# Kernel optimization log

Measured on AMD Instinct MI355X. Metric: run time of the kernel, lower is better.

Reference implementation:

```python
"""Hybrid decoder trunk: DEPTH layers with Hymba-style parallel head groups.

Each layer:
  xn = RMSNorm(h)
  one combined input projection xn @ w_in, columns partitioned into
    [q | k | v | forget logits]  -> forgetting-attention head group (8 heads x 128)
    [u | v]                      -> chunked causal spatial-gating MLP head group (4 heads x 128)
    [pool channels]              -> multi-scale causal pooling head group (4 groups x 128)
  concat(head-group outputs) @ w_out added to the residual
  h += SwiGLU(RMSNorm(h))
  h += (p[i] @ w_ple_proj) * sigmoid(RMSNorm(h) @ w_ple_gate)   (per-layer input embedding)

Inputs:  x (BATCH, SEQ, D_MODEL), p (DEPTH, BATCH, SEQ, 256), per-layer weights stacked on a leading DEPTH axis.
Output:  (BATCH, SEQ, D_MODEL)
"""
import jax, jax.numpy as jnp
from jax import lax

D_MODEL = 2048
BATCH = 4
SEQ = 2048
DEPTH = 4

D_MIX = D_MODEL
HEAD_DIM = 128
ATTN_WIDTH = D_MIX // 2
N_ATTN_HEADS = ATTN_WIDTH // HEAD_DIM
GMLP_WIDTH = D_MIX // 4
N_GMLP_HEADS = 4
GMLP_HEAD_DIM = GMLP_WIDTH // N_GMLP_HEADS
POOL_WIDTH = D_MIX - ATTN_WIDTH - GMLP_WIDTH
N_POOL_GROUPS = 4
POOL_GROUP_DIM = POOL_WIDTH // N_POOL_GROUPS
POOL_WINDOWS = (2, 4, 8, 16)
CHUNK = 128
Q_BLOCK = 128
D_PLE = 256
D_FF = -(-8 * D_MODEL // (3 * 256)) * 256
EPS = 1e-6

D_PROJ = 3 * ATTN_WIDTH + N_ATTN_HEADS + 2 * GMLP_WIDTH + POOL_WIDTH
SPLIT_POINTS = (
    ATTN_WIDTH,
    2 * ATTN_WIDTH,
    3 * ATTN_WIDTH,
    3 * ATTN_WIDTH + N_ATTN_HEADS,
    3 * ATTN_WIDTH + N_ATTN_HEADS + GMLP_WIDTH,
    3 * ATTN_WIDTH + N_ATTN_HEADS + 2 * GMLP_WIDTH,
)


def rms_norm(x, gain):
    xf = x.astype(jnp.float32)
    y = xf * lax.rsqrt(jnp.mean(xf * xf, axis=-1, keepdims=True) + EPS)
    return (y * gain.astype(jnp.float32)).astype(x.dtype)


def fox_attention(q, k, v, log_f):
    """Forgetting attention. q,k,v: (B,S,H,Dh); log_f: (B,S,H) float32.
    logit[t,s] = q_t.k_s / sqrt(Dh) + sum_{s<j<=t} log f_j, causal. Returns (B,S,H*Dh)."""
    B, S, H, Dh = q.shape
    nb = S // Q_BLOCK
    c = jnp.cumsum(log_f, axis=1)
    q_blocks = q.reshape(B, nb, Q_BLOCK, H, Dh).transpose(1, 0, 3, 2, 4)
    cq_blocks = c.reshape(B, nb, Q_BLOCK, H).transpose(1, 0, 3, 2)
    pos_blocks = jnp.arange(S, dtype=jnp.int32).reshape(nb, Q_BLOCK)
    kh = k.transpose(0, 2, 1, 3)
    vh = v.transpose(0, 2, 1, 3)
    ck = c.transpose(0, 2, 1)
    kpos = jnp.arange(S, dtype=jnp.int32)
    scale = Dh ** -0.5

    def one_block(args):
        q_blk, cq_blk, qpos = args
        s = jnp.einsum('bhqd,bhkd->bhqk', q_blk, kh, preferred_element_type=jnp.float32) * scale
        s = s + (cq_blk[..., :, None] - ck[:, :, None, :])
        s = jnp.where(qpos[:, None] >= kpos[None, :], s, -jnp.inf)
        w = jax.nn.softmax(s, axis=-1)
        return jnp.einsum('bhqk,bhkd->bhqd', w.astype(vh.dtype), vh)

    out = lax.map(one_block, (q_blocks, cq_blocks, pos_blocks))
    return out.transpose(1, 0, 3, 2, 4).reshape(B, S, H * Dh)


def gmlp_mixer(u, v, v_gain, w_s, b_s):
    """Chunked causal spatial gating: u * (W_s v + b) within 128-position chunks.
    u,v: (B,S,GMLP_WIDTH); v_gain: (G,Dg); w_s: (G,CHUNK,CHUNK); b_s: (G,CHUNK)."""
    B, S, _ = u.shape
    nc = S // CHUNK
    u = jax.nn.gelu(u)
    v = jax.nn.gelu(v).reshape(B, S, N_GMLP_HEADS, GMLP_HEAD_DIM)
    v = rms_norm(v, v_gain).reshape(B, nc, CHUNK, N_GMLP_HEADS, GMLP_HEAD_DIM)
    w = w_s * jnp.tril(jnp.ones((CHUNK, CHUNK), w_s.dtype))[None]
    mixed = jnp.einsum('gts,bnsgc->bntgc', w, v) + b_s.T[None, None, :, :, None]
    return u * mixed.reshape(B, S, GMLP_WIDTH)


def pool_mixer(xp, w_pool, scale):
    """Multi-scale causal pooling: per channel group g, trailing mean over POOL_WINDOWS[g]
    positions minus the token, then per-group linear map and per-channel scale.
    xp: (B,S,POOL_WIDTH); w_pool: (G,Dp,Dp); scale: (POOL_WIDTH,)."""
    B, S, _ = xp.shape
    x4 = xp.reshape(B, S, N_POOL_GROUPS, POOL_GROUP_DIM)
    cs = jnp.cumsum(x4.astype(jnp.float32), axis=1)
    cpad = jnp.concatenate([jnp.zeros((B, 1, N_POOL_GROUPS, POOL_GROUP_DIM), jnp.float32), cs], axis=1)
    t = jnp.arange(S, dtype=jnp.int32)[:, None]
    win = jnp.asarray(POOL_WINDOWS, dtype=jnp.int32)[None, :]
    lo = jnp.maximum(t + 1 - win, 0)
    cnt = (t + 1 - lo).astype(jnp.float32)
    g_idx = jnp.arange(N_POOL_GROUPS, dtype=jnp.int32)[None, :]
    window_sum = cs - cpad[:, lo, g_idx, :]
    d = (window_sum / cnt[None, :, :, None] - x4.astype(jnp.float32)).astype(xp.dtype)
    y = jnp.einsum('bsgc,gcd->bsgd', d, w_pool)
    return y.reshape(B, S, POOL_WIDTH) * scale


def setup_inputs(seed: int = 0) -> dict:
    key = jax.random.key(seed)
    ks = jax.random.split(key, 20)
    f32 = jnp.float32

    def nrm(k, shape, s):
        return jax.random.normal(k, shape, f32) * s

    def gain(k, shape):
        return 1.0 + 0.05 * jax.random.normal(k, shape, f32)

    return {
        "x": jax.random.normal(ks[0], (BATCH, SEQ, D_MODEL), f32),
        "p": jax.random.normal(ks[1], (DEPTH, BATCH, SEQ, D_PLE), f32),
        "norm_mix": gain(ks[2], (DEPTH, D_MODEL)),
        "w_in": nrm(ks[3], (DEPTH, D_MODEL, D_PROJ), D_MODEL ** -0.5),
        "q_norm": gain(ks[4], (DEPTH, HEAD_DIM)),
        "k_norm": gain(ks[5], (DEPTH, HEAD_DIM)),
        "forget_bias": 3.0 + 0.5 * jax.random.normal(ks[6], (DEPTH, N_ATTN_HEADS), f32),
        "gmlp_v_norm": gain(ks[7], (DEPTH, N_GMLP_HEADS, GMLP_HEAD_DIM)),
        "gmlp_w_s": nrm(ks[8], (DEPTH, N_GMLP_HEADS, CHUNK, CHUNK), CHUNK ** -0.5),
        "gmlp_b_s": 1.0 + 0.1 * jax.random.normal(ks[9], (DEPTH, N_GMLP_HEADS, CHUNK), f32),
        "pool_w": nrm(ks[10], (DEPTH, N_POOL_GROUPS, POOL_GROUP_DIM, POOL_GROUP_DIM), POOL_GROUP_DIM ** -0.5),
        "pool_scale": 1.0 + 0.1 * jax.random.normal(ks[11], (DEPTH, POOL_WIDTH), f32),
        "w_out": nrm(ks[12], (DEPTH, D_MIX, D_MODEL), D_MIX ** -0.5),
        "norm_ffn": gain(ks[13], (DEPTH, D_MODEL)),
        "w_ffn_gate": nrm(ks[14], (DEPTH, D_MODEL, D_FF), D_MODEL ** -0.5),
        "w_ffn_up": nrm(ks[15], (DEPTH, D_MODEL, D_FF), D_MODEL ** -0.5),
        "w_ffn_down": nrm(ks[16], (DEPTH, D_FF, D_MODEL), D_FF ** -0.5),
        "norm_ple": gain(ks[17], (DEPTH, D_MODEL)),
        "w_ple_gate": nrm(ks[18], (DEPTH, D_MODEL, D_MODEL), D_MODEL ** -0.5),
        "w_ple_proj": nrm(ks[19], (DEPTH, D_PLE, D_MODEL), D_PLE ** -0.5),
    }


def reference(x, p, norm_mix, w_in, q_norm, k_norm, forget_bias, gmlp_v_norm, gmlp_w_s, gmlp_b_s,
              pool_w, pool_scale, w_out, norm_ffn, w_ffn_gate, w_ffn_up, w_ffn_down,
              norm_ple, w_ple_gate, w_ple_proj):
    B, S, _ = x.shape
    h = x
    for i in range(DEPTH):
        xn = rms_norm(h, norm_mix[i])
        proj = xn @ w_in[i]
        q, k, v, f_logit, gu, gv, xp = jnp.split(proj, SPLIT_POINTS, axis=-1)
        q = rms_norm(q.reshape(B, S, N_ATTN_HEADS, HEAD_DIM), q_norm[i])
        k = rms_norm(k.reshape(B, S, N_ATTN_HEADS, HEAD_DIM), k_norm[i])
        v = v.reshape(B, S, N_ATTN_HEADS, HEAD_DIM)
        log_f = jax.nn.log_sigmoid((f_logit + forget_bias[i]).astype(jnp.float32))
        y_attn = fox_attention(q, k, v, log_f)
        y_gmlp = gmlp_mixer(gu, gv, gmlp_v_norm[i], gmlp_w_s[i], gmlp_b_s[i])
        y_pool = pool_mixer(xp, pool_w[i], pool_scale[i])
        mix = jnp.concatenate([y_attn, y_gmlp, y_pool], axis=-1)
        h = h + mix @ w_out[i]
        xn = rms_norm(h, norm_ffn[i])
        h = h + (jax.nn.silu(xn @ w_ffn_gate[i]) * (xn @ w_ffn_up[i])) @ w_ffn_down[i]
        gate = jax.nn.sigmoid(rms_norm(h, norm_ple[i]) @ w_ple_gate[i])
        h = h + (p[i] @ w_ple_proj[i]) * gate
    return h
```

## Files before the change

### kernel.hip

```cpp
#include <hip/hip_runtime.h>
#include <hip/hip_cooperative_groups.h>
#include <cstdio>
#include <cstdint>
namespace cg = cooperative_groups;
#ifndef REP_PRO
#define REP_PRO 1
#define REP_A 1
#define REP_C 1
#define REP_ATT 1
#define REP_F 1
#define REP_N 1
#define REP_SYNC 1
#endif
namespace pg8 {
#define PG8_LAS __attribute__((address_space(3)))
typedef unsigned short bf16_t;
typedef short bf16x8 __attribute__((ext_vector_type(8)));
typedef float f32x4 __attribute__((ext_vector_type(4)));
typedef unsigned u32x4 __attribute__((ext_vector_type(4)));
constexpr int BM = 256, BK = 64, HALF = 128, HTB = HALF * BK * 2  , STAGE_BYTES = 8 * HTB, NXCD = 8, WGM = 8;

__host__ __device__ __forceinline__ int lds_byte(int r, int c) { const int st = (r >> 4) * 2 + (c >> 5), rr = r & 15, cc = c & 31, ob = rr * 64 + cc * 2; return st * 1024 + (ob ^ (((ob >> 9) & 1) << 5)); }
__host__ __device__ __forceinline__ void stage_rc(int b, int& R, int& C) { const int st = b / 1024, sb = b % 1024, swz = sb ^ (((sb >> 9) & 1) << 5); R = (st >> 1) * 16 + swz / 64; C = (st & 1) * 32 + (swz % 64) / 2; }
__host__ __device__ __forceinline__ int perm32(int rho) { const int n = rho >> 4, i = rho & 15; return 8 * (i >> 2) + 4 * n + (i & 3); }
// ... 204 lines not shown
#pragma unroll
        for (int a = 0; a < 2; ++a)
#pragma unroll
            for (int b = 0; b < 2; ++b)
#pragma unroll
                for (int m = 0; m < 4; ++m)
#pragma unroll
                    for (int n = 0; n < 2; ++n) acc[a][b][m][n] = (f32x4){0.f, 0.f, 0.f, 0.f};
        cur = nxt; cA = nA; cB = nB; ++ui;
        if constexpr (ALIGN_EPI) { if (wr == 1) PG8_BAR; }
    }
    PG8_WAIT_V(0);
    if constexpr (!ALIGN_EPI) { if (wr == 0) PG8_BAR; }
    PG8_BAR;
    if constexpr (Epi::AFTER_DRAIN) { E.fused(acc, cur, wr, wc, fr, fq, lds, wid, lane); S.done(cur); }
#undef PG8_SA
#undef PG8_SB
#undef PG8_STAGE
#undef PG8_LDA
#undef PG8_LDB
#undef PG8_MMA
#undef PG8_WAIT_V
#undef PG8_WAIT_L
#undef PG8_BAR
#undef PG8_SCHED
}
}

constexpr int M = 8192, DM = 2048, SEQ = 2048, NPROJ = 4608, DPROJ_SRC = 4616, DFF = 5632, NGU = 11264, DPLE = 256, DEPTH = 4;
constexpr size_t SZ_WIN = (size_t)NPROJ * DM * 2, SZ_WOUT = (size_t)DM * DM * 2, SZ_WGU = (size_t)NGU * DM * 2, SZ_WDN = (size_t)DM * DFF * 2, SZ_WPG = SZ_WOUT, SZ_WPP = (size_t)DM * DPLE * 2;
constexpr size_t OFF_WIN = 0, OFF_WOUT = OFF_WIN + SZ_WIN, OFF_WGU = OFF_WOUT + SZ_WOUT, OFF_WDN = OFF_WGU + SZ_WGU, OFF_WPG = OFF_WDN + SZ_WDN, OFF_WPP = OFF_WPG + SZ_WPG, SZ_LAYER = OFF_WPP + SZ_WPP;
constexpr size_t WS_W = 1u << 20, WS_XN = WS_W + DEPTH * SZ_LAYER, WS_PROJ = WS_XN + (size_t)M * DM * 2, WS_MIX = WS_PROJ + (size_t)M * NPROJ * 2, WS_ACT = WS_MIX + (size_t)M * DM * 2,
                 WS_PP = WS_ACT + (size_t)M * DFF * 2, WS_PBF = WS_PP + (size_t)M * DM * 2, WS_LOGF = WS_PBF + (size_t)DEPTH * M * DPLE * 2, WS_CUM = WS_LOGF + (size_t)M * 8 * 4, WS_END = WS_CUM + (size_t)M * 8 * 4;
constexpr int LDS_BYTES = 147456;
constexpr int XB_LDS_OFF = LDS_BYTES - 64;
constexpr size_t WS_BAR = 4096;
constexpr float EPS = 1e-6f;

typedef unsigned short bf16;
typedef unsigned v4u __attribute__((ext_vector_type(4)));
typedef unsigned v2u __attribute__((ext_vector_type(2)));
typedef float f32x4 __attribute__((ext_vector_type(4)));
#define LAS __attribute__((address_space(3)))
#define LDS_WAIT() asm volatile("s_waitcnt lgkmcnt(0)" ::: "memory")
#define OPAQUE_TID() int tid; { int t_ = threadIdx.x; asm volatile("" : "+v"(t_)); tid = t_; } const int lane = tid & 63, wave = __builtin_amdgcn_readfirstlane(tid >> 6); (void)lane; (void)wave

__device__ __forceinline__ unsigned f2bf(float f) { unsigned u = __builtin_bit_cast(unsigned, f); return (u + 0x7fffu + ((u >> 16) & 1u)) >> 16; }
__device__ __forceinline__ unsigned pk2(float lo, float hi) { return f2bf(lo) | (f2bf(hi) << 16); }
__device__ __forceinline__ float bflo(unsigned w) { return __uint_as_float(w << 16); }
__device__ __forceinline__ float bfhi(unsigned w) { return __uint_as_float(w & 0xffff0000u); }
__device__ __forceinline__ float bf2f(bf16 v) { return __uint_as_float((unsigned)v << 16); }
__device__ __forceinline__ float wave_sum(float v) {
#pragma unroll
    for (int o = 1; o < 64; o <<= 1) v += __shfl_xor(v, o);
    return v;
}
__device__ __forceinline__ float gelu_tanh(float x) { const float y2 = 1.5957691216057308f * (x + 0.044715f * x * x * x); return x / (1.0f + __expf(-y2)); }
__device__ __forceinline__ float log_sigmoid(float x) { return fminf(x, 0.f) - __logf(1.0f + __expf(-fabsf(x))); }

__device__ __forceinline__ unsigned char* opq_ptr(unsigned char* p) { asm volatile("" : "+s"(p)); return p; }
struct Args { const float* in[20]; float* out; unsigned char* ws; };
enum { I_X = 0, I_P, I_NORM_MIX, I_W_IN, I_Q_NORM, I_K_NORM, I_FBIAS, I_GV_NORM, I_G_WS, I_G_BS, I_POOL_W, I_POOL_SCALE, I_W_OUT, I_NORM_FFN, I_W_GATE, I_W_UP, I_W_DOWN, I_NORM_PLE, I_W_PG, I_W_PP };

struct TrItem { const float* src; bf16* dst; int ldw, K; };
__device__ __forceinline__ TrItem tr_decode(const Args& a, int it) {
    constexpr int I_IN = 16 * 36, I_OUT = 16 * 16, I_GU = 16 * 88, I_DN = 44 * 16, I_PG = 16 * 16, I_PPN = 2 * 16, I_L = I_IN + I_OUT + I_GU + I_DN + I_PG + I_PPN;
    const int L = it / I_L; int r = it - L * I_L;
    unsigned char* wl = a.ws + WS_W + (size_t)L * SZ_LAYER;
    TrItem t;
    if (r < I_IN) { const int kb = r / 36, nb = r - kb * 36, n0 = nb * 128, c0 = n0 < 3072 ? n0 : n0 + 8;
        t.ldw = DPROJ_SRC; t.K = DM; t.src = a.in[I_W_IN] + (size_t)L * DM * DPROJ_SRC + (size_t)kb * 128 * DPROJ_SRC + c0; t.dst = (bf16*)(wl + OFF_WIN) + (size_t)n0 * DM + kb * 128; }
    else if ((r -= I_IN) < I_OUT) { const int kb = r / 16, nb = r - kb * 16, n0 = nb * 128;
        t.ldw = DM; t.K = DM; t.src = a.in[I_W_OUT] + (size_t)L * DM * DM + (size_t)kb * 128 * DM + n0; t.dst = (bf16*)(wl + OFF_WOUT) + (size_t)n0 * DM + kb * 128; }
    else if ((r -= I_OUT) < I_GU) { const int kb = r / 88, nb = r - kb * 88, n0 = nb * 128, tt = nb >> 1, half = nb & 1;
        t.ldw = DFF; t.K = DM; t.src = (half ? a.in[I_W_UP] : a.in[I_W_GATE]) + (size_t)L * DM * DFF + (size_t)kb * 128 * DFF + tt * 128; t.dst = (bf16*)(wl + OFF_WGU) + (size_t)n0 * DM + kb * 128; }
    else if ((r -= I_GU) < I_DN) { const int kb = r / 16, nb = r - kb * 16, n0 = nb * 128;
        t.ldw = DM; t.K = DFF; t.src = a.in[I_W_DOWN] + (size_t)L * DFF * DM + (size_t)kb * 128 * DM + n0; t.dst = (bf16*)(wl + OFF_WDN) + (size_t)n0 * DFF + kb * 128; }
    else if ((r -= I_DN) < I_PG) { const int kb = r / 16, nb = r - kb * 16, n0 = nb * 128;
        t.ldw = DM; t.K = DM; t.src = a.in[I_W_PG] + (size_t)L * DM * DM + (size_t)kb * 128 * DM + n0; t.dst = (bf16*)(wl + OFF_WPG) + (size_t)n0 * DM + kb * 128; }
    else { r -= I_PG; const int kb = r / 16, nb = r - kb * 16, n0 = nb * 128;
        t.ldw = DM; t.K = DPLE; t.src = a.in[I_W_PP] + (size_t)L * DPLE * DM + (size_t)kb * 128 * DM + n0; t.dst = (bf16*)(wl + OFF_WPP) + (size_t)n0 * DPLE + kb * 128; }
    return t;
}
__device__ __forceinline__ void prologue_weights(const Args& a, LAS unsigned char* lds) {
    OPAQUE_TID();
    constexpr int NITEMS = DEPTH * (16 * 36 + 16 * 16 + 16 * 88 + 44 * 16 + 16 * 16 + 2 * 16);
    constexpr int RSB = 272;
    const int ng = tid & 31, kg = tid >> 5;
    const int orow = tid >> 4, och = tid & 15;
    f32x4 v[8];
    int it = blockIdx.x;
    TrItem cur;
    if (it < NITEMS) { cur = tr_decode(a, it);
#pragma unroll
        for (int r = 0; r < 8; ++r) v[r] = *(const f32x4*)(cur.src + (size_t)(8 * kg + r) * cur.ldw + 4 * ng); }
    while (it < NITEMS) {
#pragma unroll
        for (int j = 0; j < 4; ++j) { v4u o; o.x = pk2(v[0][j], v[1][j]); o.y = pk2(v[2][j], v[3][j]); o.z = pk2(v[4][j], v[5][j]); o.w = pk2(v[6][j], v[7][j]);
            *(LAS v4u*)(lds + (4 * ng + j) * RSB + 16 * kg) = o; }
        __syncthreads();
        const int nit = it + gridDim.x; const TrItem out = cur;
        if (nit < NITEMS) { cur = tr_decode(a, nit);
#pragma unroll
            for (int r = 0; r < 8; ++r) v[r] = *(const f32x4*)(cur.src + (size_t)(8 * kg + r) * cur.ldw + 4 * ng); }
#pragma unroll
        for (int j = 0; j < 4; ++j) { const int n = orow + 32 * j; const v4u o = *(const LAS v4u*)(lds + n * RSB + 16 * och);
            *(v4u*)(out.dst + (size_t)n * out.K + 8 * och) = o; }
        __syncthreads();
        it = nit;
    }
    { const size_t n8 = (size_t)DEPTH * M * DPLE / 8; const float* p = a.in[I_P]; bf16* pb = (bf16*)(a.ws + WS_PBF);
      for (size_t i = (size_t)blockIdx.x * 512 + tid; i < n8; i += (size_t)gridDim.x * 512) {
          const f32x4 x0 = *(const f32x4*)(p + i * 8), x1 = *(const f32x4*)(p + i * 8 + 4);
          v4u o; o.x = pk2(x0[0], x0[1]); o.y = pk2(x0[2], x0[3]); o.z = pk2(x1[0], x1[1]); o.w = pk2(x1[2], x1[3]);
          *(v4u*)(pb + i * 8) = o; } }
}

__device__ __forceinline__ void norm_phase(const float* h, const float* gain, bf16* xn, bool with_f, const float* win_l, const float* fbias, float* logf,
                                           unsigned char* lds) {
    OPAQUE_TID();
    float* wf = (float*)lds;
    if (with_f) {
        for (int c = tid; c < DM; c += 512) {
            const f32x4 x0 = *(const f32x4*)(win_l + (size_t)c * DPROJ_SRC + 3072), x1 = *(const f32x4*)(win_l + (size_t)c * DPROJ_SRC + 3076);
            wf[0 * DM + c] = x0[0]; wf[1 * DM + c] = x0[1]; wf[2 * DM + c] = x0[2]; wf[3 * DM + c] = x0[3];
            wf[4 * DM + c] = x1[0]; wf[5 * DM + c] = x1[1]; wf[6 * DM + c] = x1[2]; wf[7 * DM + c] = x1[3]; }
        __syncthreads();
    }
    const int gw = blockIdx.x * 8 + wave, NGW = gridDim.x * 8;
    f32x4 g[8];
#pragma unroll
    for (int j = 0; j < 8; ++j) g[j] = *(const f32x4*)(gain + 4 * lane + 256 * j);
    for (int row = gw; row < M; row += NGW) {
        const f32x4* xr = (const f32x4*)(h + (size_t)row * DM) + lane;
        f32x4 v[8]; float ss = 0.f;
#pragma unroll
        for (int j = 0; j < 8; ++j) { v[j] = xr[64 * j]; ss += (v[j][0] * v[j][0] + v[j][1] * v[j][1]) + (v[j][2] * v[j][2] + v[j][3] * v[j][3]); }
        ss = wave_sum(ss);
        const float rinv = 1.0f / sqrtf(ss * (1.0f / DM) + EPS);
        v2u* o8 = (v2u*)(xn + (size_t)row * DM) + lane;
#pragma unroll
        for (int j = 0; j < 8; ++j) { v[j] = v[j] * rinv * g[j]; v2u w; w.x = pk2(v[j][0], v[j][1]); w.y = pk2(v[j][2], v[j][3]); o8[64 * j] = w; }
        if (with_f) {
            float f[8];
#pragma unroll
            for (int hh = 0; hh < 8; ++hh) { float s = 0.f;
#pragma unroll
                for (int j = 0; j < 8; ++j) { const f32x4 w = *(const f32x4*)(wf + hh * DM + 4 * lane + 256 * j); s += (v[j][0] * w[0] + v[j][1] * w[1]) + (v[j][2] * w[2] + v[j][3] * w[3]); }
                f[hh] = wave_sum(s); asm volatile("" ::: "memory"); }
            float mine = f[0];
#pragma unroll
            for (int hh = 1; hh < 8; ++hh) mine = (lane == hh) ? f[hh] : mine;
            if (lane < 8) logf[(size_t)row * 8 + lane] = log_sigmoid(mine + fbias[lane]);
        }
    }
    if (with_f) __syncthreads();
}

__device__ __forceinline__ void post_phase(bf16* proj, const float* qg, const float* kg, const float* logf, float* cum) {
    OPAQUE_TID();
    const int gw = blockIdx.x * 8 + wave, NGW = gridDim.x * 8;
    const int d0 = 8 * (lane & 15);
    float gq[8], gk[8];
#pragma unroll
    for (int e = 0; e < 8; ++e) { gq[e] = qg[d0 + e]; gk[e] = kg[d0 + e]; }
    for (int row = gw; row < M; row += NGW) {
        v4u* pr = (v4u*)(proj + (size_t)row * NPROJ);
#pragma unroll
        for (int j = 0; j < 4; ++j) {
            const v4u w = pr[lane + 64 * j];
            float x[8] = {bflo(w.x), bfhi(w.x), bflo(w.y), bfhi(w.y), bflo(w.z), bfhi(w.z), bflo(w.w), bfhi(w.w)};
            float ss = 0.f;
#pragma unroll
            for (int e = 0; e < 8; ++e) ss += x[e] * x[e];
            ss += __shfl_xor(ss, 1); ss += __shfl_xor(ss, 2); ss += __shfl_xor(ss, 4); ss += __shfl_xor(ss, 8);
            const float rinv = 1.0f / sqrtf(ss * (1.0f / 128.0f) + EPS);
#pragma unroll
            for (int e = 0; e < 8; ++e) x[e] = x[e] * rinv * (j < 2 ? gq[e] : gk[e]);
            v4u o; o.x = pk2(x[0], x[1]); o.y = pk2(x[2], x[3]); o.z = pk2(x[4], x[5]); o.w = pk2(x[6], x[7]);
            pr[lane + 64 * j] = o;
        }
    }
    for (int bh = blockIdx.x; bh < 32; bh += gridDim.x) if (wave == 0) {
        const int b = bh >> 3, hh = bh & 7;
        float loc[32]; float run = 0.f;
#pragma unroll
        for (int i = 0; i < 32; ++i) { run += logf[((size_t)(b * SEQ + lane * 32 + i)) * 8 + hh]; loc[i] = run; }
        float inc = run;
#pragma unroll
        for (int o = 1; o < 64; o <<= 1) { const float t = __shfl_up(inc, o); if (lane >= o) inc += t; }
        const float excl = inc - run;
#pragma unroll
        for (int i = 0; i < 32; ++i) cum[(size_t)bh * SEQ + lane * 32 + i] = excl + loc[i];
    }
}

#define XB_TMO      128
#define XB_XCNT(j)  (256  + 64 * (j))
#define XB_XSUB(j)  (1280 + 64 * (j))
#define XB_XGEN(j)  (2304 + 64 * (j))
#define XB_TOP      3328
#define XB_TOPGEN   3392
#define XCD_BAR_WORDS 3456
#define XB_SPIN_CAP (1u << 18)

__device__ __forceinline__ unsigned xb_ld(unsigned* p)              { return __hip_atomic_load(p, __ATOMIC_RELAXED, __HIP_MEMORY_SCOPE_AGENT); }
__device__ __forceinline__ unsigned xb_add(unsigned* p, unsigned v) { return __hip_atomic_fetch_add(p, v, __ATOMIC_RELAXED, __HIP_MEMORY_SCOPE_AGENT); }
__device__ __forceinline__ unsigned xb_xcc_id() { return (unsigned)__builtin_amdgcn_s_getreg((3 << 11) | 20) & 0xFu; }
#define XB_SPIN(cond, bar) do { unsigned _sp = 0; while (cond) { __builtin_amdgcn_s_sleep(1); \
    if ((++_sp & 255u) == 0u) { if (xb_ld(&(bar)[XB_TMO])) break; if (_sp > XB_SPIN_CAP) { atomicAdd(&(bar)[XB_TMO], 1u); break; } } } } while (0)

struct XcdBarrier {
    unsigned* bar; unsigned x;
    volatile LAS unsigned* st;
};

__device__ __forceinline__ XcdBarrier xcd_barrier_post(unsigned* bar, volatile LAS unsigned* st) {
    XcdBarrier b; b.bar = bar; b.x = xb_xcc_id(); b.st = st;
    if (threadIdx.x == 0) (void)xb_add(&bar[XB_XCNT(b.x)], 1u);
    return b;
}
__device__ __forceinline__ void xcd_barrier_complete(unsigned* bar, unsigned x, unsigned& nloc, unsigned& nx) {
    const unsigned G = gridDim.x * gridDim.y * gridDim.z;
    unsigned sum, cnt, mine, sp = 0u;
    for (;;) {
        sum = 0u; cnt = 0u; mine = 0u;
#pragma unroll
        for (unsigned j = 0; j < 16; ++j) { const unsigned c = xb_ld(&bar[XB_XCNT(j)]); sum += c; cnt += (c > 0u) ? 1u : 0u; mine = (j == x) ? c : mine; }
        if (sum == G) break;
        __builtin_amdgcn_s_sleep(1);
        if ((++sp & 255u) == 0u) { if (xb_ld(&bar[XB_TMO])) break; if (sp > XB_SPIN_CAP) { atomicAdd(&bar[XB_TMO], 1u); break; } }
    }
    nloc = mine > 0u ? mine : 1u; nx = cnt > 0u ? cnt : 1u;
}

__device__ __forceinline__ void xcd_barrier(const XcdBarrier& b) {
    asm volatile("s_waitcnt vmcnt(0)" ::: "memory");
    __syncthreads();
    if (threadIdx.x == 0) {
        unsigned* bar = b.bar;
        __builtin_amdgcn_s_waitcnt(0);
        unsigned nloc = b.st[0], nx = b.st[1];
        if (nloc == 0u) { xcd_barrier_complete(bar, b.x, nloc, nx); b.st[0] = nloc; b.st[1] = nx; }
        const unsigned old = xb_add(&bar[XB_XSUB(b.x)], 1u);
        const unsigned gen = old / nloc;
        if (old + 1u == (gen + 1u) * nloc) {
            __builtin_amdgcn_fence(__ATOMIC_RELEASE, "agent");
            asm volatile("s_waitcnt vmcnt(0)" ::: "memory");
            const unsigned og = xb_add(&bar[XB_TOP], 1u);
            const unsigned tg = og / nx;
            if (og + 1u == (tg + 1u) * nx) xb_add(&bar[XB_TOPGEN], 1u);
            else XB_SPIN(xb_ld(&bar[XB_TOPGEN]) == tg, bar);
            __builtin_amdgcn_fence(__ATOMIC_ACQUIRE, "agent");
            xb_add(&bar[XB_XGEN(b.x)], 1u);
            asm volatile("s_waitcnt vmcnt(0)" ::: "memory");
        } else {
            XB_SPIN(xb_ld(&bar[XB_XGEN(b.x)]) == gen, bar);
            __builtin_amdgcn_fence(__ATOMIC_ACQUIRE, "agent");
            asm volatile("s_waitcnt vmcnt(0)" ::: "memory");
        }
    }
    __syncthreads();
}


typedef short mm_bf16x8 __attribute__((ext_vector_type(8)));
constexpr int MXS = 136;

__device__ __forceinline__ void gmlp_mfma(const bf16* proj, const float* vgain, const float* wsp, const float* bs, bf16* mix, unsigned char* lds_) {
    bf16* Wl = (bf16*)lds_;
    bf16* Vt = (bf16*)lds_ + 128 * MXS;
    for (int item = blockIdx.x; item < 256; item += gridDim.x) {
        OPAQUE_TID();
        const int g = item & 3, n = (item >> 2) & 15, b = item >> 6;
        const size_t row0 = (size_t)b * SEQ + n * 128;
        { const float* wg = wsp + (size_t)g * 128 * 128;
#pragma unroll 4
          for (int i = 0; i < 8; ++i) { const int e = (i * 512 + tid) * 4, t = e >> 7, s = e & 127;
              const f32x4 w = *(const f32x4*)(wg + e);
              v2u o; o.x = pk2(s <= t ? w[0] : 0.f, s + 1 <= t ? w[1] : 0.f); o.y = pk2(s + 2 <= t ? w[2] : 0.f, s + 3 <= t ? w[3] : 0.f);
              *(v2u*)(Wl + t * MXS + s) = o; } }
        for (int i = 0; i < 16; ++i) { const int s = wave * 16 + i;
            const unsigned w = *(const unsigned*)(proj + (row0 + s) * NPROJ + 3584 + g * 128 + 2 * lane);
            const float v0 = gelu_tanh(bflo(w)), v1 = gelu_tanh(bfhi(w));
            const float ss = wave_sum(v0 * v0 + v1 * v1); const float rinv = 1.0f / sqrtf(ss * (1.0f / 128.0f) + EPS);
            Vt[(2 * lane) * MXS + s] = (bf16)f2bf(v0 * rinv * vgain[g * 128 + 2 * lane]); Vt[(2 * lane + 1) * MXS + s] = (bf16)f2bf(v1 * rinv * vgain[g * 128 + 2 * lane + 1]); }
        __syncthreads();
        { const int fr = lane & 15, fq = lane >> 4;
          f32x4 acc[8];
#pragma unroll
          for (int cb = 0; cb < 8; ++cb) acc[cb] = (f32x4){0.f, 0.f, 0.f, 0.f};
          const int nkc = (16 * (wave + 1) + 31) >> 5;
          for (int kc = 0; kc < nkc; ++kc) {
              const mm_bf16x8 af = *(const mm_bf16x8*)(Wl + (16 * wave + fr) * MXS + kc * 32 + fq * 8);
#pragma unroll
              for (int cb = 0; cb < 8; ++cb) { const mm_bf16x8 bf = *(const mm_bf16x8*)(Vt + (16 * cb + fr) * MXS + kc * 32 + fq * 8);
                  acc[cb] = __builtin_amdgcn_mfma_f32_16x16x32_bf16(bf, af, acc[cb], 0, 0, 0); } }
          const int t = 16 * wave + fr; const float bt = bs[g * 128 + t];
#pragma unroll
          for (int cb = 0; cb < 8; ++cb) { const int c = 16 * cb + 4 * fq;
              const v2u uw = *(const v2u*)(proj + (row0 + t) * NPROJ + 3072 + g * 128 + c);
              v2u o; o.x = pk2(gelu_tanh(bflo(uw.x)) * (acc[cb][0] + bt), gelu_tanh(bfhi(uw.x)) * (acc[cb][1] + bt));
              o.y = pk2(gelu_tanh(bflo(uw.y)) * (acc[cb][2] + bt), gelu_tanh(bfhi(uw.y)) * (acc[cb][3] + bt));
              *(v2u*)(mix + (row0 + t) * DM + 1024 + g * 128 + c) = o; } }
        __syncthreads();
    }
}

__device__ __forceinline__ void pool_mfma(const bf16* proj, const float* pw, const float* pscale, bf16* mix, unsigned char* lds_) {
    bf16* Wt = (bf16*)lds_;
    bf16* Dl = (bf16*)lds_ + 128 * MXS;
    for (int item = blockIdx.x; item < 256; item += gridDim.x) {
        OPAQUE_TID();
        const int g = item & 3, tb = item >> 2; const size_t row0 = (size_t)tb * 128; const int sbase = (tb * 128) % SEQ;
        const int win = 2 << g;
        { const float* wg = pw + (size_t)g * 128 * 128;
#pragma unroll 4
          for (int i = 0; i < 8; ++i) { const int e = (i * 512 + tid) * 4, c = e >> 7, dd = e & 127;
              const f32x4 w = *(const f32x4*)(wg + e);
              Wt[(dd + 0) * MXS + c] = (bf16)f2bf(w[0]); Wt[(dd + 1) * MXS + c] = (bf16)f2bf(w[1]); Wt[(dd + 2) * MXS + c] = (bf16)f2bf(w[2]); Wt[(dd + 3) * MXS + c] = (bf16)f2bf(w[3]); } }
        { const int r0 = wave * 16; const bf16* xp = proj + 4096 + g * 128 + 2 * lane;
          float x0[31], x1[31];
#pragma unroll
          for (int k = 0; k < 31; ++k) { const int r = r0 - 15 + k; unsigned w = 0u;
              if (sbase + r >= 0) w = *(const unsigned*)(xp + (size_t)((long)row0 + r) * NPROJ);
              x0[k] = bflo(w); x1[k] = bfhi(w); }
#pragma unroll
          for (int i = 0; i < 16; ++i) { const int k = i + 15, s = sbase + r0 + i;
              float s0 = 0.f, s1 = 0.f;
#pragma unroll
              for (int j = 0; j < 16; ++j) { if (j < win) { s0 += x0[k - j]; s1 += x1[k - j]; } }
              const int cnt = (s + 1 < win) ? (s + 1) : win; const float ic = 1.0f / (float)cnt;
              *(unsigned*)(Dl + (r0 + i) * MXS + 2 * lane) = pk2(s0 * ic - x0[k], s1 * ic - x1[k]); } }
        __syncthreads();
        { const int fr = lane & 15, fq = lane >> 4;
          f32x4 acc[8];
#pragma unroll
          for (int db = 0; db < 8; ++db) acc[db] = (f32x4){0.f, 0.f, 0.f, 0.f};
#pragma unroll
          for (int kc = 0; kc < 4; ++kc) {
              const mm_bf16x8 af = *(const mm_bf16x8*)(Dl + (16 * wave + fr) * MXS + kc * 32 + fq * 8);
#pragma unroll
              for (int db = 0; db < 8; ++db) { const mm_bf16x8 bf = *(const mm_bf16x8*)(Wt + (16 * db + fr) * MXS + kc * 32 + fq * 8);
                  acc[db] = __builtin_amdgcn_mfma_f32_16x16x32_bf16(bf, af, acc[db], 0, 0, 0); } }
          const int s = 16 * wave + fr;
#pragma unroll
          for (int db = 0; db < 8; ++db) { const int dd = 16 * db + 4 * fq; const f32x4 sc = *(const f32x4*)(pscale + g * 128 + dd);
              v2u o; o.x = pk2(acc[db][0] * sc[0], acc[db][1] * sc[1]); o.y = pk2(acc[db][2] * sc[2], acc[db][3] * sc[3]);
              *(v2u*)(mix + (row0 + s) * DM + 1536 + g * 128 + dd) = o; } }
        __syncthreads();
    }
}

namespace fa {
constexpr int D = 128;
constexpr float THR = 8.f;
constexpr bool WSKIP = false;
constexpr int KVP = 4608, QP = 4608, OP = 2048;
constexpr float SCALE = 0.08838834764831845f;
constexpr int NW = 8, QBLK = 32, KVBLK = 64, QB = NW * QBLK;
constexpr int SHM_V = KVBLK * D * 2, SHM_K = KVBLK * D * 2;
constexpr int BIAS_OFF = 2 * SHM_V + 2 * SHM_K + NW * 64 * 4;
constexpr int Q_OFF = BIAS_OFF + 2048 * 4;
constexpr int FA_LDS_BYTES = Q_OFF + 8 * 8192;

typedef short bf16x8 __attribute__((ext_vector_type(8)));
typedef short s16x4 __attribute__((ext_vector_type(4)));
typedef float f32x16 __attribute__((ext_vector_type(16)));
typedef float f32x4 __attribute__((ext_vector_type(4)));
typedef unsigned u32x4 __attribute__((ext_vector_type(4)));
template <class A, class Bt> struct same_t { static constexpr bool v = false; };
template <class A> struct same_t<A, A> { static constexpr bool v = true; };

#define KSWZ(row, colB) ((row) * 256 + ((colB) ^ (((row) & 7) << 4)))
#define SBAR() __builtin_amdgcn_sched_barrier(0)
__device__ __forceinline__ int v_st(int k, int c) { const int kk = (k & ~0xC) | ((k & 4) << 1) | ((k & 8) >> 1); return ((kk >> 3) * 4 + (c >> 5)) * 512 + ((kk & 7) * 32 + (c & 31)) * 2; }
__device__ __forceinline__ int v_rd_base(int lane) { return ((lane & 3) << 3) | (((lane >> 2) & 3) << 6) | (((lane >> 4) & 1) << 5) | (((lane >> 5) & 1) << 8); }
constexpr int v_rd_off(int d0, int ks, int half) { return d0 * 512 + ks * 4096 + half * 2048; }
__device__ __forceinline__ int crow(int r, int hi) { return (r & 3) + 8 * (r >> 2) + 4 * hi; }
__device__ __forceinline__ unsigned cvtpk(float lo, float hi) {
    unsigned r; asm volatile("v_cvt_pk_bf16_f32 %0, %1, %2" : "=v"(r) : "v"(lo), "v"(hi)); return r;
}
__device__ __forceinline__ bf16x8 pack8(f32x4 a, f32x4 b) {
    u32x4 w = {cvtpk(a[0], a[1]), cvtpk(a[2], a[3]), cvtpk(b[0], b[1]), cvtpk(b[2], b[3])};
    return *reinterpret_cast<bf16x8*>(&w);
}
template <class T> __device__ __forceinline__ bf16x8 load8(const T* p) {
    if constexpr (same_t<T, float>::v) { return pack8(*(const f32x4*)p, *(const f32x4*)(p + 4)); }
    else { return *reinterpret_cast<const bf16x8*>(p); }
}
__device__ __forceinline__ void mask_tile(f32x16& p0, f32x16& p1, int dq, unsigned W) {
    const float NEG = -__builtin_inff();
#pragma unroll
    for (int r = 0; r < 16; ++r) {
        const int c = (r & 3) + 8 * (r >> 2);
// ... 152 lines not shown
#pragma unroll
        for (int e = 8; e < 16; ++e) S.tq[e] = *(const f32x4*)QROW(e); SBAR(); }
#undef QROW
    pv_tile<0, SK>(o, vb0, pa0, pa1, pa2, pa3, ACT(even ? NT - 2 : NT - 1));
    if (even) { MASKT(pB0, pB1, NT - 1); partialSM(pB0, pB1, m_reg, mnB, alB); __syncthreads(); RESC(alB);
        finishSM(pB0, pB1, alB, l_reg, pa0, pa1, pa2, pa3); SBAR(); pv_tile<1, SK>(o, vb0, pa0, pa1, pa2, pa3, ACT(NT - 1)); }
    SBAR(); SEAM_K0();
    if (hi == 0) li_l[r32] = l_reg; asm volatile("s_waitcnt lgkmcnt(0)" ::: "memory");
    float rli[16];
#pragma unroll
    for (int r = 0; r < 16; ++r) rli[r] = __builtin_amdgcn_rcpf(li_l[crow(r, hi)]);
    TOut* Ow = cur.O + (size_t)(wid * QBLK) * OP;
#pragma unroll
    for (int r = 0; r < 16; ++r) { const int orow = crow(r, hi);
#pragma unroll
        for (int d0 = 0; d0 < 4; ++d0) { const float v = o[d0][r] * rli[r];
            if constexpr (same_t<TOut, float>::v) { Ow[(size_t)orow * OP + d0 * 32 + r32] = v; }
            else { const float vn = __shfl_xor(v, 1);
                   if ((r32 & 1) == 0) *(unsigned*)(Ow + (size_t)orow * OP + d0 * 32 + r32) = cvtpk(v, vn); } } }
    if constexpr (F32) {
#pragma unroll
        for (int d0 = 0; d0 < 8; ++d0) (void)S.tq[2 * d0]; }
    __syncthreads();
#undef RESC
#undef KBASE
#undef ACT
#undef MASKT
#undef SEAM_K0
#undef HALF_STEP
}
#undef ROW
#undef VMW
#undef VMWN
#undef SLOAD_H
#undef SWRITE_HK
#undef SWRITE_HV
#undef SWRITE_H
#undef SLOAD_F
#undef SWRITE_KF
#undef SWRITE_VF

#undef KSWZ
#undef SBAR
}

__device__ __forceinline__ void attn_phase(const bf16* proj, const float* cum, bf16* mix, unsigned char* lds_) {
    char* lds = (char*)lds_;
    for (int item = blockIdx.x; item < 256; item += gridDim.x) {
        OPAQUE_TID();
        const int bh = (item & 7) * 4 + ((item >> 3) & 3), qb = 7 - (item >> 5);
        const int b = bh >> 3, hh = bh & 7;
        float* bias = (float*)(lds + fa::BIAS_OFF);
        const float* cb = cum + (size_t)bh * SEQ;
        const int nk = (qb + 1) * 256;
        for (int s = tid; s < nk; s += 512) bias[s] = -cb[s] * (1.0f / fa::SCALE);
        fa::BlockRef<bf16, bf16> cur;
        cur.Q = proj + (size_t)(b * SEQ + qb * 256) * NPROJ + hh * 128; cur.K = proj + (size_t)(b * SEQ) * NPROJ + 1024 + hh * 128; cur.V = cur.K + 1024;
        cur.O = mix + (size_t)(b * SEQ + qb * 256) * DM + hh * 128; cur.P0 = qb * 256;
        fa::Seam<bf16> S;
        fa::causal_swa_prime<bf16, bf16>(cur, SEQ, lds, S, tid);
        fa::causal_swa_block<bf16, bf16>(cur, cur, SEQ, SEQ, lds, S, tid);
    }
}

__global__ void __launch_bounds__(512, 2) fwd(Args a) {
    extern __shared__ __attribute__((aligned(16))) unsigned char lds[];
    cg::grid_group grid = cg::this_grid();
#define OPQ_WS() opq_ptr(a.ws)
#define XN ((bf16*)(OPQ_WS() + WS_XN))
#define PROJ ((bf16*)(OPQ_WS() + WS_PROJ))
#define MIX ((bf16*)(OPQ_WS() + WS_MIX))
#define ACT ((bf16*)(OPQ_WS() + WS_ACT))
#define PP ((bf16*)(OPQ_WS() + WS_PP))
#define PBF ((bf16*)(OPQ_WS() + WS_PBF))
#define LOGF ((float*)(OPQ_WS() + WS_LOGF))
#define CUM ((float*)(OPQ_WS() + WS_CUM))
#define H ((float*)opq_ptr((unsigned char*)a.out))
    PG8_LAS unsigned char* ring = (PG8_LAS unsigned char*)lds;
    const int G = gridDim.x, bx = blockIdx.x;
    { volatile LAS unsigned* st0 = (volatile LAS unsigned*)((LAS unsigned char*)lds + XB_LDS_OFF); if (threadIdx.x < 2) st0[threadIdx.x] = 0u; }
    __syncthreads();
    const XcdBarrier xbar = xcd_barrier_post((unsigned*)(a.ws + WS_BAR), (volatile LAS unsigned*)((LAS unsigned char*)lds + XB_LDS_OFF));
#define GRID_SYNC() xcd_barrier(xbar)

    for (int rep_ = 0; rep_ < REP_PRO; ++rep_) prologue_weights(a, (LAS unsigned char*)lds);
    norm_phase(a.in[I_X], a.in[I_NORM_MIX], XN, true, a.in[I_W_IN], a.in[I_FBIAS], LOGF, lds);
    grid.sync();

#pragma unroll 1
    for (int L = 0; L < DEPTH; ++L) {
#define WL(off) ((const bf16*)(OPQ_WS() + WS_W + (size_t)L * SZ_LAYER + (off)))
#define Win WL(OFF_WIN)
#define Wout WL(OFF_WOUT)
#define Wgu WL(OFF_WGU)
#define Wdn WL(OFF_WDN)
#define Wpg WL(OFF_WPG)
#define Wpp WL(OFF_WPP)
        for (int rep_ = 0; rep_ < REP_A; ++rep_) {
        { pg8::Gemm g{XN, Win, M, NPROJ, DM}; pg8::StaticOrder S; S.init(M, NPROJ, G, bx);
          pg8::EpiBf16<0> E{PROJ, NPROJ, nullptr, 0, 0, 1.f};
          pg8::gemm_phase<pg8::EpiBf16<0>, pg8::StaticOrder, true, true>(ring, g, S, E); }
        { pg8::Gemm g{PBF + (size_t)L * M * DPLE, Wpp, M, DM, DPLE}; pg8::StaticOrder S; S.init(M, DM, G, bx);
          pg8::EpiBf16<0> E{PP, DM, nullptr, 0, 0, 1.f};
          pg8::gemm_phase<pg8::EpiBf16<0>, pg8::StaticOrder, true, true>(ring, g, S, E); }
        }
        GRID_SYNC();
        post_phase(PROJ, a.in[I_Q_NORM] + L * 128, a.in[I_K_NORM] + L * 128, LOGF, CUM);
        GRID_SYNC();
        for (int rep_ = 0; rep_ < REP_C; ++rep_) {
        gmlp_mfma(PROJ, a.in[I_GV_NORM] + L * 512, a.in[I_G_WS] + (size_t)L * 4 * 128 * 128, a.in[I_G_BS] + L * 512, MIX, lds);
        pool_mfma(PROJ, a.in[I_POOL_W] + (size_t)L * 4 * 128 * 128, a.in[I_POOL_SCALE] + L * 512, MIX, lds);
        for (int rep2_ = 0; rep2_ < REP_ATT; ++rep2_) attn_phase(PROJ, CUM, MIX, lds);
        }
        for (int rep_ = 0; rep_ < REP_SYNC; ++rep_) GRID_SYNC();
        { pg8::Gemm g{MIX, Wout, M, DM, DM}; pg8::StaticOrder S; S.init(M, DM, G, bx);
          pg8::EpiRes E{L == 0 ? a.in[I_X] : H, H, DM};
          pg8::gemm_phase<pg8::EpiRes, pg8::StaticOrder, true, true>(ring, g, S, E); }
        GRID_SYNC();
        for (int rep_ = 0; rep_ < REP_N; ++rep_) norm_phase(H, a.in[I_NORM_FFN] + L * DM, XN, false, nullptr, nullptr, nullptr, lds);
        GRID_SYNC();
        for (int rep_ = 0; rep_ < REP_F; ++rep_) { pg8::Gemm g{XN, Wgu, M, NGU, DM}; pg8::StaticOrder S; S.init(M, NGU, G, bx);
          pg8::EpiSwiglu E{ACT, DFF};
          pg8::gemm_phase<pg8::EpiSwiglu, pg8::StaticOrder, true, true>(ring, g, S, E); }
        GRID_SYNC();
        { pg8::Gemm g{ACT, Wdn, M, DM, DFF}; pg8::StaticOrder S; S.init(M, DM, G, bx);
          pg8::EpiRes E{H, H, DM};
          pg8::gemm_phase<pg8::EpiRes, pg8::StaticOrder, true, true>(ring, g, S, E); }
        GRID_SYNC();
        for (int rep_ = 0; rep_ < REP_N; ++rep_) norm_phase(H, a.in[I_NORM_PLE] + L * DM, XN, false, nullptr, nullptr, nullptr, lds);
        GRID_SYNC();
        { pg8::Gemm g{XN, Wpg, M, DM, DM}; pg8::StaticOrder S; S.init(M, DM, G, bx);
          pg8::EpiPle E{H, H, PP, DM};
          pg8::gemm_phase<pg8::EpiPle, pg8::StaticOrder, true, true>(ring, g, S, E); }
        if (L + 1 < DEPTH) {
            GRID_SYNC();
            norm_phase(H, a.in[I_NORM_MIX] + (L + 1) * DM, XN, true, a.in[I_W_IN] + (size_t)(L + 1) * DM * DPROJ_SRC, a.in[I_FBIAS] + (L + 1) * 8, LOGF, lds);
            GRID_SYNC();
        }
    }
}

extern "C" void kernel_launch(void* const* d_in, const int* in_sizes, int n_in, void* d_out, int out_size, void* d_ws, size_t ws_size, hipStream_t stream) {
    static int grid = 0;
    if (grid == 0) {
        if (n_in != 20 || out_size != M * DM || ws_size < WS_END) { fprintf(stderr, "kernel_launch: unexpected shapes (n_in %d out %d ws %zu, need %zu)\n", n_in, out_size, ws_size, (size_t)WS_END); grid = -1; return; }
        int dev = 0, cus = 0, per_cu = 0;
        (void)hipGetDevice(&dev); (void)hipDeviceGetAttribute(&cus, hipDeviceAttributeMultiprocessorCount, dev);
        if (hipFuncSetAttribute((const void*)fwd, hipFuncAttributeMaxDynamicSharedMemorySize, LDS_BYTES) != hipSuccess) fprintf(stderr, "kernel_launch: hipFuncSetAttribute failed\n");
        if (hipOccupancyMaxActiveBlocksPerMultiprocessor(&per_cu, (const void*)fwd, 512, LDS_BYTES) != hipSuccess || per_cu < 1) { fprintf(stderr, "kernel_launch: occupancy query gave %d\n", per_cu); per_cu = 1; }
        (void)hipGetLastError();
        if (cus <= 0) cus = 256;
        grid = cus * per_cu;
    }
    if (grid < 0) return;
    Args a{};
    for (int i = 0; i < 20; ++i) a.in[i] = (const float*)d_in[i];
    a.out = (float*)d_out; a.ws = (unsigned char*)d_ws;
    if (hipMemsetAsync((char*)d_ws + WS_BAR, 0, XCD_BAR_WORDS * 4, stream) != hipSuccess) fprintf(stderr, "kernel_launch: memset of barrier words failed\n");
    void* args[] = {&a};
    hipError_t e = hipLaunchCooperativeKernel((void*)fwd, dim3(grid), dim3(512), args, LDS_BYTES, stream);
    if (e != hipSuccess) fprintf(stderr, "cooperative launch failed: %s (grid %d)\n", hipGetErrorString(e), grid);
}
```

Measured before the change: 4.482 ms.

## Overlap next-layer weight conversion with GEMM tail idle blocks

The prologue now converts and transposes only layer 0's fp32 weights to bf16. Conversion for each later layer is split across two points inside the previous layer: after the input-projection GEMMs and after the gate/up GEMM. It runs only on blocks that sit idle in the last tile wave, so the serial prologue shrinks. Separately, the gMLP and pooling mixers now run on only the upper half of the grid, which halves their parallelism. Both changes risk longer phase times if the idle blocks are not actually free or if the mixers become the critical path.

```diff
diff --git a/kernel.hip b/kernel.hip
--- a/kernel.hip
+++ b/kernel.hip
@@ -310,14 +310,15 @@
         t.ldw = DM; t.K = DPLE; t.src = a.in[I_W_PP] + (size_t)L * DPLE * DM + (size_t)kb * 128 * DM + n0; t.dst = (bf16*)(wl + OFF_WPP) + (size_t)n0 * DPLE + kb * 128; }
     return t;
 }
-__device__ __forceinline__ void prologue_weights(const Args& a, LAS unsigned char* lds) {
+constexpr int I_LAYER = 16 * 36 + 16 * 16 + 16 * 88 + 44 * 16 + 16 * 16 + 2 * 16;
+__device__ __forceinline__ void convert_weights(const Args& a, LAS unsigned char* lds, int it_lo, int it_hi, int wg_i, int wg_n) {
     OPAQUE_TID();
-    constexpr int NITEMS = DEPTH * (16 * 36 + 16 * 16 + 16 * 88 + 44 * 16 + 16 * 16 + 2 * 16);
+    const int NITEMS = it_hi;
     constexpr int RSB = 272;
     const int ng = tid & 31, kg = tid >> 5;
     const int orow = tid >> 4, och = tid & 15;
     f32x4 v[8];
-    int it = blockIdx.x;
+    int it = it_lo + wg_i;
     TrItem cur;
     if (it < NITEMS) { cur = tr_decode(a, it);
 #pragma unroll
@@ -327,7 +328,7 @@
         for (int j = 0; j < 4; ++j) { v4u o; o.x = pk2(v[0][j], v[1][j]); o.y = pk2(v[2][j], v[3][j]); o.z = pk2(v[4][j], v[5][j]); o.w = pk2(v[6][j], v[7][j]);
             *(LAS v4u*)(lds + (4 * ng + j) * RSB + 16 * kg) = o; }
         __syncthreads();
-        const int nit = it + gridDim.x; const TrItem out = cur;
+        const int nit = it + wg_n; const TrItem out = cur;
         if (nit < NITEMS) { cur = tr_decode(a, nit);
 #pragma unroll
             for (int r = 0; r < 8; ++r) v[r] = *(const f32x4*)(cur.src + (size_t)(8 * kg + r) * cur.ldw + 4 * ng); }
@@ -337,6 +338,10 @@
         __syncthreads();
         it = nit;
     }
+}
+
+__device__ __forceinline__ void convert_p(const Args& a) {
+    OPAQUE_TID();
     { const size_t n8 = (size_t)DEPTH * M * DPLE / 8; const float* p = a.in[I_P]; bf16* pb = (bf16*)(a.ws + WS_PBF);
       for (size_t i = (size_t)blockIdx.x * 512 + tid; i < n8; i += (size_t)gridDim.x * 512) {
           const f32x4 x0 = *(const f32x4*)(p + i * 8), x1 = *(const f32x4*)(p + i * 8 + 4);
@@ -498,7 +503,9 @@
 __device__ __forceinline__ void gmlp_mfma(const bf16* proj, const float* vgain, const float* wsp, const float* bs, bf16* mix, unsigned char* lds_) {
     bf16* Wl = (bf16*)lds_;
     bf16* Vt = (bf16*)lds_ + 128 * MXS;
-    for (int item = blockIdx.x; item < 256; item += gridDim.x) {
+    const int half_ = gridDim.x >> 1;
+    if ((int)blockIdx.x < half_) return;
+    for (int item = blockIdx.x - half_; item < 256; item += gridDim.x - half_) {
         OPAQUE_TID();
         const int g = item & 3, n = (item >> 2) & 15, b = item >> 6;
         const size_t row0 = (size_t)b * SEQ + n * 128;
@@ -538,7 +545,9 @@
 __device__ __forceinline__ void pool_mfma(const bf16* proj, const float* pw, const float* pscale, bf16* mix, unsigned char* lds_) {
     bf16* Wt = (bf16*)lds_;
     bf16* Dl = (bf16*)lds_ + 128 * MXS;
-    for (int item = blockIdx.x; item < 256; item += gridDim.x) {
+    const int half_ = gridDim.x >> 1;
+    if ((int)blockIdx.x < half_) return;
+    for (int item = blockIdx.x - half_; item < 256; item += gridDim.x - half_) {
         OPAQUE_TID();
         const int g = item & 3, tb = item >> 2; const size_t row0 = (size_t)tb * 128; const int sbase = (tb * 128) % SEQ;
         const int win = 2 << g;
@@ -857,8 +866,10 @@
     __syncthreads();
     const XcdBarrier xbar = xcd_barrier_post((unsigned*)(a.ws + WS_BAR), (volatile LAS unsigned*)((LAS unsigned char*)lds + XB_LDS_OFF));
 #define GRID_SYNC() xcd_barrier(xbar)
-
-    for (int rep_ = 0; rep_ < REP_PRO; ++rep_) prologue_weights(a, (LAS unsigned char*)lds);
+    constexpr int CONV_SPLIT = 1940;
+
+    convert_weights(a, (LAS unsigned char*)lds, 0, I_LAYER, bx, G);
+    convert_p(a);
     norm_phase(a.in[I_X], a.in[I_NORM_MIX], XN, true, a.in[I_W_IN], a.in[I_FBIAS], LOGF, lds);
     grid.sync();
 
@@ -878,6 +889,10 @@
         { pg8::Gemm g{PBF + (size_t)L * M * DPLE, Wpp, M, DM, DPLE}; pg8::StaticOrder S; S.init(M, DM, G, bx);
           pg8::EpiBf16<0> E{PP, DM, nullptr, 0, 0, 1.f};
           pg8::gemm_phase<pg8::EpiBf16<0>, pg8::StaticOrder, true, true>(ring, g, S, E); }
+        }
+        if (L + 1 < DEPTH) {
+            const int ntile = (M / 256) * (NPROJ / 256), maxu = (ntile + G - 1) / G, rem = ntile - (maxu - 1) * G, first_idle = (rem >= G) ? 0 : rem;
+            if (bx >= first_idle) convert_weights(a, (LAS unsigned char*)lds, (L + 1) * I_LAYER, (L + 1) * I_LAYER + CONV_SPLIT, bx - first_idle, G - first_idle);
         }
         GRID_SYNC();
         post_phase(PROJ, a.in[I_Q_NORM] + L * 128, a.in[I_K_NORM] + L * 128, LOGF, CUM);
@@ -897,6 +912,10 @@
         for (int rep_ = 0; rep_ < REP_F; ++rep_) { pg8::Gemm g{XN, Wgu, M, NGU, DM}; pg8::StaticOrder S; S.init(M, NGU, G, bx);
           pg8::EpiSwiglu E{ACT, DFF};
           pg8::gemm_phase<pg8::EpiSwiglu, pg8::StaticOrder, true, true>(ring, g, S, E); }
+        if (L + 1 < DEPTH) {
+            const int ntile = (M / 256) * (NGU / 256), maxu = (ntile + G - 1) / G, rem = ntile - (maxu - 1) * G, first_idle = (rem >= G) ? 0 : rem;
+            if (bx >= first_idle) convert_weights(a, (LAS unsigned char*)lds, (L + 1) * I_LAYER + CONV_SPLIT, (L + 2) * I_LAYER, bx - first_idle, G - first_idle);
+        }
         GRID_SYNC();
         { pg8::Gemm g{ACT, Wdn, M, DM, DFF}; pg8::StaticOrder S; S.init(M, DM, G, bx);
           pg8::EpiRes E{H, H, DM};
```

Result: no change. 4.468 ms (-0.3%).
